# Kernel tuning notes

Hardware: AMD Instinct MI355X
Metric: run time of the kernel (lower is better)

Reference implementation:

```python
import math
import jax, jax.numpy as jnp
from jax import lax
import numpy as np

D_MODEL = 2048
BATCH = 4
SEQ = 4096
DEPTH = 4

MIX_WIDTH = D_MODEL // 2
N_BRANCH = 4
Q_BLOCK = 128
DA_QK_DIM = 64
DA_V_DIM = 2 * DA_QK_DIM
DA_HEADS = MIX_WIDTH // DA_V_DIM
HG_DK = 128
HG_DV = 128
HG_HEADS = MIX_WIDTH // HG_DK
HG_CHUNK = 64
RW_HEAD = 64
RW_HEADS = MIX_WIDTH // RW_HEAD
RW_W_RANK = 64
RW_A_RANK = 64
RW_V_RANK = 32
RW_LN_EPS = 64e-5
SB_DIM = 128
SB_HEADS = MIX_WIDTH // SB_DIM
REL_BUCKETS = 32
REL_MAX_DIST = 128
LN_EPS = 1e-5
RMS_EPS = 1e-6
DEEPNORM_ALPHA = (2 * DEPTH) ** 0.25
DEEPNORM_BETA = (8 * DEPTH) ** -0.25

RW_MIX = 3 * MIX_WIDTH + RW_W_RANK + RW_A_RANK
COL_SIZES = (
    DA_HEADS * 2 * DA_QK_DIM, DA_HEADS * 2 * DA_QK_DIM, DA_HEADS * DA_V_DIM, MIX_WIDTH,
    HG_HEADS * HG_DK, HG_HEADS * HG_DK, HG_HEADS * HG_DV, MIX_WIDTH,
    RW_MIX, MIX_WIDTH,
    SB_HEADS * SB_DIM, SB_HEADS * SB_DIM, SB_HEADS * SB_DIM, MIX_WIDTH,
    N_BRANCH * D_MODEL,
)
IN_COLS = sum(COL_SIZES)
SPLIT_POINTS = tuple(int(c) for c in np.cumsum(COL_SIZES)[:-1])
RW_SPLITS = (MIX_WIDTH, 2 * MIX_WIDTH, 3 * MIX_WIDTH, 3 * MIX_WIDTH + RW_W_RANK)
MERGE_SPLITS = tuple(D_MODEL * i for i in range(1, N_BRANCH))


def layer_norm(x, g, b, eps=LN_EPS):
    xf = x.astype(jnp.float32)
    mu = jnp.mean(xf, -1, keepdims=True)
    var = jnp.mean(jnp.square(xf - mu), -1, keepdims=True)
    return ((xf - mu) * lax.rsqrt(var + eps) * g + b).astype(x.dtype)


def rms_norm(x, g, eps=RMS_EPS):
    xf = x.astype(jnp.float32)
    return (xf * lax.rsqrt(jnp.mean(xf * xf, -1, keepdims=True) + eps) * g).astype(x.dtype)


def token_shift(z):
    return jnp.pad(z[:, :-1], ((0, 0), (1, 0), (0, 0)))


def t5_bucket(dist):
    max_exact = REL_BUCKETS // 2
    n = jnp.maximum(dist, 0)
    nf = jnp.maximum(n, 1).astype(jnp.float32)
    large = max_exact + (jnp.log(nf / max_exact) / math.log(REL_MAX_DIST / max_exact)
                         * (REL_BUCKETS - max_exact)).astype(jnp.int32)
    large = jnp.minimum(large, REL_BUCKETS - 1)
    return jnp.where(n < max_exact, n, large)


def diff_attention(q, k, v, rel_table, lam, subln_g, layer):
    B, S, H, _, Dk = q.shape
    Dv = v.shape[-1]
    lam_init = 0.8 - 0.6 * math.exp(-0.3 * layer)
    lamf = lam.astype(jnp.float32)
    lam_full = jnp.exp(jnp.sum(lamf[0] * lamf[1])) - jnp.exp(jnp.sum(lamf[2] * lamf[3])) + lam_init
    nb = S // Q_BLOCK
    qb = q.reshape(B, nb, Q_BLOCK, H, 2, Dk).transpose(1, 0, 2, 3, 4, 5)
    kpos = jnp.arange(S)
    scale = Dk ** -0.5

    def block(args):
        qi, bi = args
        qpos = bi * Q_BLOCK + jnp.arange(Q_BLOCK)
        dist = qpos[:, None] - kpos[None, :]
        bias = rel_table[t5_bucket(dist)].astype(jnp.float32).transpose(2, 0, 1)
        s = jnp.einsum('bqhmd,bkhmd->bhmqk', qi, k).astype(jnp.float32) * scale + bias[None, :, None]
        s = jnp.where((dist >= 0)[None, None, None], s, -jnp.inf)
        p = jax.nn.softmax(s, axis=-1)
        a = p[:, :, 0] - lam_full * p[:, :, 1]
        return jnp.einsum('bhqk,bkhd->bqhd', a.astype(v.dtype), v)

    o = lax.map(block, (qb, jnp.arange(nb)))
    o = o.transpose(1, 0, 2, 3, 4).reshape(B, S, H, Dv)
    o = rms_norm(o, subln_g) * (1.0 - lam_init)
    return o.reshape(B, S, H * Dv)


def hgrn2_chunked(q, log_f, k, i):
    B, S, H, Dk = q.shape
    Dv = i.shape[-1]
    nc = S // HG_CHUNK
    f32 = jnp.float32

    def to_chunks(t):
        return t.astype(f32).reshape(B, nc, HG_CHUNK, H, t.shape[-1]).transpose(1, 0, 3, 2, 4)

    causal = jnp.tril(jnp.ones((HG_CHUNK, HG_CHUNK), dtype=bool))[:, :, None]

    def step(state, xs):
        qc, lfc, kc, ic = xs
        b = jnp.cumsum(lfc, axis=2)
        inter = jnp.einsum('bhcd,bhde->bhce', qc * jnp.exp(b), state)
        diff = b[:, :, :, None, :] - b[:, :, None, :, :]
        decay = jnp.exp(jnp.where(causal, diff, -jnp.inf))
        scores = jnp.sum(qc[:, :, :, None, :] * decay * kc[:, :, None, :, :], axis=-1)
        intra = jnp.einsum('bhts,bhse->bhte', scores, ic)
        b_last = b[:, :, -1:, :]
        state = (jnp.exp(b_last[:, :, 0, :])[..., None] * state
                 + jnp.einsum('bhsd,bhse->bhde', kc * jnp.exp(b_last - b), ic))
        return state, inter + intra

    state0 = jnp.zeros((B, H, Dk, Dv), f32)
    _, o = lax.scan(step, state0, (to_chunks(q), to_chunks(log_f), to_chunks(k), to_chunks(i)))
    return o.transpose(1, 0, 3, 2, 4).reshape(B, S, H, Dv)


def rwkv7_scan(r, w, k, v, a, b):
    B, S, H, N = r.shape

    def step(state, xs):
        rt, wt, kt, vt, at, bt = xs
        sa = jnp.einsum('bhvk,bhk->bhv', state, at)
        state = state * wt[:, :, None, :] + sa[..., None] * bt[:, :, None, :] + vt[..., None] * kt[:, :, None, :]
        return state, jnp.einsum('bhvk,bhk->bhv', state, rt)

    xs = tuple(t.transpose(1, 0, 2, 3) for t in (r, w, k, v, a, b))
    _, o = lax.scan(step, jnp.zeros((B, H, N, N), jnp.float32), xs)
    return o.transpose(1, 0, 2, 3)


def rwkv7_branch(zm, zg, v_gate_logit, v_first, mu, w0, w2, a0, a2, k_k, k_a, r_k, lnx_g, lnx_b):
    B, S, _ = zm.shape
    dt = zm.dtype
    f32 = jnp.float32
    zm = (zm + (token_shift(zm) - zm) * mu).astype(f32)
    r, k, v, wd, ad = jnp.split(zm, RW_SPLITS, axis=-1)
    w_log = -jax.nn.softplus(-(w0 + jnp.tanh(wd) @ w2)) - 0.5
    decay = jnp.exp(-jnp.exp(w_log))
    a = jax.nn.sigmoid(a0 + ad @ a2)
    if v_first is None:
        v_first = v
    else:
        v = v + (v_first - v) * jax.nn.sigmoid(v_gate_logit.astype(f32))

    def hd(t):
        return t.reshape(B, S, RW_HEADS, RW_HEAD)

    kk = hd(k * k_k)
    kk = kk / jnp.maximum(jnp.sqrt(jnp.sum(kk * kk, -1, keepdims=True)), 1e-12)
    k = k * (1.0 + (a - 1.0) * k_a)
    rh, kh, vh, ah = hd(r), hd(k), hd(v), hd(a)
    o = rwkv7_scan(rh, hd(decay), kh, vh, -kk, kk * ah)
    mu_o = jnp.mean(o, -1, keepdims=True)
    var_o = jnp.mean(jnp.square(o - mu_o), -1, keepdims=True)
    g_h = lnx_g.reshape(RW_HEADS, RW_HEAD)
    b_h = lnx_b.reshape(RW_HEADS, RW_HEAD)
    o = (o - mu_o) * lax.rsqrt(var_o + RW_LN_EPS) * g_h + b_h
    o = o + jnp.sum(rh * kh * r_k, -1, keepdims=True) * vh
    y = o.reshape(B, S, MIX_WIDTH).astype(dt) * jax.nn.silu(zg)
    return y, v_first


def stick_breaking_attention(q, k, v):
    B, S, H, D = q.shape
    nb = S // Q_BLOCK
    qb = q.reshape(B, nb, Q_BLOCK, H, D).transpose(1, 0, 2, 3, 4)
    kpos = jnp.arange(S)
    scale = D ** -0.5

    def block(args):
        qi, bi = args
        qpos = bi * Q_BLOCK + jnp.arange(Q_BLOCK)
        strict = (qpos[:, None] > kpos[None, :])[None, None]
        z = jnp.einsum('bqhd,bkhd->bhqk', qi, k).astype(jnp.float32) * scale
        log_beta = jax.nn.log_sigmoid(z)
        log_keep = jnp.where(strict, jax.nn.log_sigmoid(-z), 0.0)
        between = lax.cumsum(log_keep, axis=3, reverse=True) - log_keep
        wgt = jnp.where(strict, jnp.exp(log_beta + between), 0.0)
        return jnp.einsum('bhqk,bkhd->bqhd', wgt.astype(v.dtype), v)

    o = lax.map(block, (qb, jnp.arange(nb)))
    return o.transpose(1, 0, 2, 3, 4).reshape(B, S, H * D)


def setup_inputs(seed: int = 0) -> dict:
    key = jax.random.key(seed)
    ks = jax.random.split(key, 32)
    nrm = jax.random.normal
    f32 = jnp.float32
    L1 = DEPTH - 1
    return {
        'x': nrm(ks[0], (BATCH, SEQ, D_MODEL), f32),
        'w_in': nrm(ks[1], (DEPTH, D_MODEL, IN_COLS), f32) * D_MODEL ** -0.5,
        'rel_bias': nrm(ks[2], (REL_BUCKETS, DA_HEADS), f32) * 0.5,
        'da_lambda': nrm(ks[3], (DEPTH, 4, DA_QK_DIM), f32) * 0.1,
        'da_subln': 1.0 + 0.02 * nrm(ks[4], (DEPTH, DA_V_DIM), f32),
        'hg_lower': nrm(ks[5], (DEPTH, HG_HEADS * HG_DK), f32) * 0.5,
        'hg_norm': 1.0 + 0.02 * nrm(ks[6], (DEPTH, HG_DV), f32),
        'rw_mu': jax.random.uniform(ks[7], (DEPTH, RW_MIX), f32),
        'rw_w0': jax.random.uniform(ks[8], (DEPTH, MIX_WIDTH), f32, -6.0, -1.0),
        'rw_w2': nrm(ks[9], (DEPTH, RW_W_RANK, MIX_WIDTH), f32) * 0.1 * RW_W_RANK ** -0.5,
        'rw_a0': nrm(ks[10], (DEPTH, MIX_WIDTH), f32) * 0.1,
        'rw_a2': nrm(ks[11], (DEPTH, RW_A_RANK, MIX_WIDTH), f32) * 0.5 * RW_A_RANK ** -0.5,
        'rw_v1': nrm(ks[12], (L1, D_MODEL, RW_V_RANK), f32) * D_MODEL ** -0.5,
        'rw_v_mu': jax.random.uniform(ks[13], (L1, RW_V_RANK), f32),
        'rw_v0': 1.0 + 0.1 * nrm(ks[14], (L1, MIX_WIDTH), f32),
        'rw_v2': nrm(ks[15], (L1, RW_V_RANK, MIX_WIDTH), f32) * 0.5 * RW_V_RANK ** -0.5,
        'rw_kk': 0.85 + 0.05 * nrm(ks[16], (DEPTH, MIX_WIDTH), f32),
        'rw_ka': 1.0 + 0.05 * nrm(ks[17], (DEPTH, MIX_WIDTH), f32),
        'rw_rk': nrm(ks[18], (DEPTH, RW_HEADS, RW_HEAD), f32) * 0.1,
        'rw_lnx_g': 1.0 + 0.02 * nrm(ks[19], (DEPTH, MIX_WIDTH), f32),
        'rw_lnx_b': 0.02 * nrm(ks[20], (DEPTH, MIX_WIDTH), f32),
        'w_branch': nrm(ks[21], (DEPTH, N_BRANCH, MIX_WIDTH, D_MODEL), f32) * MIX_WIDTH ** -0.5,
        'w_out': nrm(ks[22], (DEPTH, D_MODEL, D_MODEL), f32) * D_MODEL ** -0.5 * DEEPNORM_BETA,
        'ln_g': 1.0 + 0.02 * nrm(ks[23], (DEPTH, D_MODEL), f32),
        'ln_b': 0.02 * nrm(ks[24], (DEPTH, D_MODEL), f32),
    }


def reference(x, w_in, rel_bias, da_lambda, da_subln, hg_lower, hg_norm, rw_mu, rw_w0, rw_w2, rw_a0,
              rw_a2, rw_v1, rw_v_mu, rw_v0, rw_v2, rw_kk, rw_ka, rw_rk, rw_lnx_g, rw_lnx_b,
              w_branch, w_out, ln_g, ln_b):
    B, S, _ = x.shape
    f32 = jnp.float32
    lbs = jnp.cumsum(jax.nn.softmax(hg_lower.astype(f32), axis=0), axis=0)
    lbs = lbs - lbs[0:1]
    h = x
    v_first = None
    for l in range(DEPTH):
        z = h @ w_in[l]
        (a_q, a_k, a_v, a_g, h_q, h_f, h_i, h_g, r_mix, r_g,
         s_q, s_k, s_v, s_g, m_g) = jnp.split(z, SPLIT_POINTS, axis=-1)

        y_a = diff_attention(a_q.reshape(B, S, DA_HEADS, 2, DA_QK_DIM), a_k.reshape(B, S, DA_HEADS, 2, DA_QK_DIM),
                             a_v.reshape(B, S, DA_HEADS, DA_V_DIM), rel_bias, da_lambda[l], da_subln[l], l)
        y_a = y_a * jax.nn.silu(a_g)

        lb = lbs[l]
        zf = h_f.astype(f32)
# ... rest of the reference not shown
```

## Files before the change

### kernel.hip

```cpp
#ifdef EMU
#include "emu.h"
#else
#include <hip/hip_runtime.h>
#include <cstdio>
#include <cstdint>
#endif

#ifndef CFG_D_MODEL
#define CFG_D_MODEL 2048
#endif
#ifndef CFG_BATCH
#define CFG_BATCH 4
#endif
#ifndef CFG_SEQ
#define CFG_SEQ 4096
#endif
#ifndef CFG_DEPTH
#define CFG_DEPTH 4
#endif
constexpr int D = CFG_D_MODEL, NB = CFG_BATCH, S = CFG_SEQ, L = CFG_DEPTH, MIX = D / 2, M = NB * S;
constexpr int AH = MIX / 128, HH = MIX / 128, RH = MIX / 64, SH = MIX / 128;
constexpr int RW_MIX = 3 * MIX + 128;
constexpr int C_AQ = 0, C_AK = MIX, C_AV = 2 * MIX, C_AG = 3 * MIX, C_HQ = 4 * MIX, C_HF = 5 * MIX, C_HI = 6 * MIX, C_HG = 7 * MIX;
constexpr int C_RM = 8 * MIX, C_RG = C_RM + RW_MIX, C_SQ = C_RG + MIX, C_SK = C_SQ + MIX, C_SV = C_SK + MIX, C_SG = C_SV + MIX, C_MG = C_SG + MIX;
// ... 470 lines not shown
            float den = 0.f; for (int l = 0; l < L; ++l) den += expf(p->in[I_HGLOW][(size_t)l * MIX + c] - mx);
            float cum = 0.f; for (int l = 0; l < L; ++l) { if (l > 0) cum += expf(p->in[I_HGLOW][(size_t)l * MIX + c] - mx) / den;
                LB[(size_t)l * MIX + c] = cum; LB[(size_t)(L + l) * MIX + c] = (l > 0) ? logf(cum) : -1e30f; LB[(size_t)(2 * L + l) * MIX + c] = log1pf(-cum); } }
        for (int i = tid; i < AH * 132; i += 512) { const int h = i / 132, d = i % 132; const int bk = (d >= 128) ? 31 : t5_bucket(d); BT[i] = p->in[I_REL][bk * AH + h] * LOG2E; }
    }
}
constexpr int ATT_KSTR = 272, ATT_VSTR = 320;
constexpr int ATT_K_OFF = 0, ATT_V_OFF = 64 * ATT_KSTR, ATT_BUF = ATT_V_OFF + 64 * ATT_VSTR, ATT_BT_OFF = 2 * ATT_BUF, ATT_X_OFF = 0;
struct KVRegs { u32x4 k[2], v[2]; };
DI void load_kv(KVRegs& rg, const bf16_t* Z, size_t row0, int kcol, int vcol, int tid) {
#pragma unroll
    for (int i = 0; i < 2; ++i) { const int pc = tid + 512 * i, row = pc >> 4, c16 = pc & 15;
        rg.k[i] = *(const u32x4*)(Z + (row0 + row) * ZLD + kcol + c16 * 8);
        rg.v[i] = *(const u32x4*)(Z + (row0 + row) * ZLD + vcol + c16 * 8); }
}
DI void store_kv(const KVRegs& rg, lptr lds, int tid) {
#pragma unroll
    for (int i = 0; i < 2; ++i) { const int pc = tid + 512 * i, row = pc >> 4, c16 = pc & 15;
        *(LAS u32x4*)(lds + ATT_K_OFF + row * ATT_KSTR + c16 * 16) = rg.k[i];
        *(LAS u32x4*)(lds + ATT_V_OFF + row * ATT_VSTR + c16 * 16) = rg.v[i]; }
}
DI void pv_acc(f32x16 (&o)[4], const f32x16& pt, lptr lds, int kh, int lane) {
    const int hh = lane >> 5, gsub = (lane >> 4) & 1, i16 = lane & 15, qq = i16 >> 2, pp = i16 & 3;
#pragma unroll
    for (int s = 0; s < 2; ++s) {
        const bf16x8 pb = pack8(pt[8 * s], pt[8 * s + 1], pt[8 * s + 2], pt[8 * s + 3], pt[8 * s + 4], pt[8 * s + 5], pt[8 * s + 6], pt[8 * s + 7]);
        const lptr vrow = lds + ATT_V_OFF + (32 * kh + 16 * s + 4 * hh + qq) * ATT_VSTR + gsub * 32 + pp * 8;
#pragma unroll
        for (int db = 0; db < 4; ++db) {
            const s16x4 lo = TR_READ(vrow + db * 64), hi = TR_READ(vrow + 8 * ATT_VSTR + db * 64);
            o[db] = MFMA32(cat4(lo, hi), pb, o[db]); }
    }
}
DI void phase_att_a(KP p, int layer, lptr lds, int unit) {
    const int tid = TID(), lane = tid & 63, wid = RFL(tid >> 6), r = lane & 31, hh = lane >> 5;
    constexpr int NQB = S / 128;
    const int qb = NQB - 1 - (unit / (NB * AH)), bh = unit % (NB * AH), h = bh % AH, b = bh / AH;
    const int mp = wid & 1, qs = wid >> 1, q0 = qb * 128, qw0 = q0 + 32 * qs, q = qw0 + r;
    const bf16_t* Z = (const bf16_t*)(p->ws + WS_Z); const size_t rowb = (size_t)b * S;
    const float* LAM = (const float*)(p->ws + SM_LAM); const float lam_full = LAM[layer], lam_init = LAM[L + layer];
    LAS float* BT = (LAS float*)(lds + ATT_BT_OFF);
    __syncthreads();
    if (tid < 132) BT[tid] = ((const float*)(p->ws + SM_BT))[h * 132 + tid];
    bf16x8 qf[4];
    { const bf16_t* qp = Z + (rowb + q) * ZLD + C_AQ + h * 128 + mp * 64 + 8 * hh; const float qsc = 0.125f * LOG2E;
#pragma unroll
      for (int ds = 0; ds < 4; ++ds) { const u32x4 w = *(const u32x4*)(qp + 16 * ds);
          qf[ds] = pack8(bflo(w.x) * qsc, bfhi(w.x) * qsc, bflo(w.y) * qsc, bfhi(w.y) * qsc, bflo(w.z) * qsc, bfhi(w.z) * qsc, bflo(w.w) * qsc, bfhi(w.w) * qsc); } }
    f32x16 o[4];
#pragma unroll
    for (int db = 0; db < 4; ++db)
#pragma unroll
        for (int i = 0; i < 16; ++i) o[db][i] = 0.f;
    float mrun = -INFINITY, lrun = 0.f;
    const int nkt = (q0 + 128) / 64;
    KVRegs rg; load_kv(rg, Z, rowb, C_AK + h * 128, C_AV + h * 128, tid);
    store_kv(rg, lds, tid);
    if (nkt > 1) load_kv(rg, Z, rowb + 64, C_AK + h * 128, C_AV + h * 128, tid);
    __syncthreads();
    for (int kt = 0; kt < nkt; ++kt) {
        const int k0 = kt * 64; const lptr buf = lds + (kt & 1) * ATT_BUF;
        if (kt + 1 < nkt) store_kv(rg, lds + ((kt + 1) & 1) * ATT_BUF, tid);
        if (kt + 2 < nkt) load_kv(rg, Z, rowb + k0 + 128, C_AK + h * 128, C_AV + h * 128, tid);
        if (k0 <= qw0 + 31) {
            const bool two = (k0 + 32 <= qw0 + 31);
            const bool far = (qw0 - (k0 + 63) >= 128);
            const float cinit = far ? BT[128] : 0.f;
            f32x16 sc0, sc1;
#pragma unroll
            for (int i = 0; i < 16; ++i) { sc0[i] = cinit; sc1[i] = cinit; }
#pragma unroll
            for (int ds = 0; ds < 4; ++ds) { sc0 = MFMA32(*(const LAS bf16x8*)(buf + ATT_K_OFF + r * ATT_KSTR + mp * 128 + ds * 32 + hh * 16), qf[ds], sc0);
                if (two) sc1 = MFMA32(*(const LAS bf16x8*)(buf + ATT_K_OFF + (32 + r) * ATT_KSTR + mp * 128 + ds * 32 + hh * 16), qf[ds], sc1); }
            if (!far) {
#pragma unroll
                for (int i = 0; i < 16; ++i) { const int d0 = q - (k0 + crow(i, hh)), d1 = d0 - 32; const int i0 = d0 < 0 ? 0 : (d0 > 128 ? 128 : d0), i1 = d1 < 0 ? 0 : (d1 > 128 ? 128 : d1);
                    sc0[i] = (d0 < 0) ? -INFINITY : sc0[i] + BT[i0]; sc1[i] = (d1 < 0 || !two) ? -INFINITY : sc1[i] + BT[i1]; }
            }
            float mx = fmaxf(sc0[0], sc1[0]);
#pragma unroll
            for (int i = 1; i < 16; ++i) mx = fmaxf(mx, fmaxf(sc0[i], sc1[i]));
            mx = fmaxf(mx, __shfl_xor(mx, 32));
            const float mnew = fmaxf(mrun, mx), alpha = ex2(mrun - mnew);
            float sum = 0.f;
#pragma unroll
            for (int i = 0; i < 16; ++i) { const float e0 = ex2(sc0[i] - mnew), e1 = ex2(sc1[i] - mnew); sc0[i] = e0; sc1[i] = e1; sum += e0 + e1; }
            sum += __shfl_xor(sum, 32);
            lrun = lrun * alpha + sum; mrun = mnew;
            if (ANY(alpha != 1.f)) {
#pragma unroll
                for (int db = 0; db < 4; ++db)
#pragma unroll
                    for (int i = 0; i < 16; ++i) o[db][i] *= alpha; }
            pv_acc(o, sc0, buf, 0, lane); if (two) pv_acc(o, sc1, buf, 1, lane);
        }
        __syncthreads();
// ... 47 lines not shown
    f32x16 o[4];
#pragma unroll
    for (int db = 0; db < 4; ++db)
#pragma unroll
        for (int i = 0; i < 16; ++i) o[db][i] = 0.f;
    float carry = 0.f;
    const int kt_hi = (q0 + 255) / 64;
    __syncthreads();
    KVRegs rg; load_kv(rg, Z, rowb + (size_t)kt_hi * 64, C_SK + h * 128, C_SV + h * 128, tid);
    store_kv(rg, lds + (kt_hi & 1) * ATT_BUF, tid);
    if (kt_hi > 0) load_kv(rg, Z, rowb + (size_t)(kt_hi - 1) * 64, C_SK + h * 128, C_SV + h * 128, tid);
    __syncthreads();
    for (int kt = kt_hi; kt >= 0; --kt) {
        const int k0 = kt * 64; const lptr buf = lds + (kt & 1) * ATT_BUF;
        if (kt > 0) store_kv(rg, lds + ((kt - 1) & 1) * ATT_BUF, tid);
        if (kt > 1) load_kv(rg, Z, rowb + k0 - 128, C_SK + h * 128, C_SV + h * 128, tid);
        if (k0 < qw0 + 31) {
#pragma unroll 1
            for (int kh = 1; kh >= 0; --kh) {
                if (k0 + 32 * kh >= qw0 + 31) continue;
                f32x16 z;
#pragma unroll
                for (int i = 0; i < 16; ++i) z[i] = 0.f;
#pragma unroll
                for (int ds = 0; ds < 8; ++ds) { const bf16x8 a = *(const LAS bf16x8*)(buf + ATT_K_OFF + (32 * kh + r) * ATT_KSTR + ds * 32 + hh * 16); z = MFMA32(a, qf[ds], z); }
                f32x16 lk; float gsum[4];
#pragma unroll
                for (int g = 0; g < 4; ++g) { gsum[g] = 0.f;
#pragma unroll
                    for (int e = 0; e < 4; ++e) { const int i = 4 * g + e; const bool valid = (k0 + 32 * kh + crow(i, hh)) < q; const float sp = fsoftplus(z[i]);
                        lk[i] = valid ? -sp : 0.f; z[i] = valid ? (z[i] - sp) : -INFINITY; gsum[g] += lk[i]; } }
                float og[4];
#pragma unroll
                for (int g = 0; g < 4; ++g) og[g] = __shfl_xor(gsum[g], 32);
                float suf[4]; float run = 0.f;
#pragma unroll
                for (int g = 3; g >= 0; --g) {
                    if (hh == 1) { suf[g] = run; run += gsum[g] + og[g]; }
                    else { suf[g] = run + og[g]; run += gsum[g] + og[g]; }
                }
#pragma unroll
                for (int g = 0; g < 4; ++g) { float inner = 0.f;
#pragma unroll
                    for (int e = 3; e >= 0; --e) { const int i = 4 * g + e; const float between = carry + suf[g] + inner; inner += lk[i]; z[i] = ex2((z[i] + between) * LOG2E); } }
                carry += run;
                pv_acc(o, z, buf, kh, lane);
            }
        }
// ... 11 lines not shown
#pragma unroll
        for (int g = 0; g < 4; ++g) { const int d = 32 * db + 8 * g + 4 * hh; const u32x2 gw = *(const u32x2*)(gp + d);
            u32x2 w; w.x = pk2(o[db][4 * g] * fsilu(bflo(gw.x)), o[db][4 * g + 1] * fsilu(bfhi(gw.x)));
            w.y = pk2(o[db][4 * g + 2] * fsilu(bflo(gw.y)), o[db][4 * g + 3] * fsilu(bfhi(gw.y)));
            *(u32x2*)(yp + d) = w; }
}
constexpr int HG_STR = 144;
constexpr int HG_QT = 0, HG_KT = 128 * HG_STR, HG_IT = 2 * 128 * HG_STR, HG_SC = 3 * 128 * HG_STR, HG_VEC = HG_SC + 64 * HG_STR;
DI bf16x8 hg_trfrag(lptr img, int col0, int dbase, int lane) {
    const int g = lane >> 4, i16 = lane & 15, qq = i16 >> 2, pp = i16 & 3;
    const lptr a = img + (dbase + 4 * g + qq) * HG_STR + (col0 + 4 * pp) * 2;
    return cat4(TR_READ(a), TR_READ(a + 16 * HG_STR));
}
constexpr int HG_NC = S / 64, HG_NCH = NB * HH * HG_NC;
DI void phase_hg_local(KP p, int layer, lptr lds, int unit) {
    const int tid = TID(), lane = tid & 63, wid = RFL(tid >> 6), g = lane >> 4, c16 = lane & 15;
    const int c = unit % HG_NC, bh = unit / HG_NC, h = bh % HH, b = bh / HH;
    const bf16_t* Z = (const bf16_t*)(p->ws + WS_Z); const size_t row0 = (size_t)b * S + (size_t)c * 64;
    const float* LBp = (const float*)(p->ws + SM_LB);
    LAS float* EBD = (LAS float*)(lds + HG_VEC); LAS float* QTOT = EBD + 128;
    const int ch = tid & 127, tq = tid >> 7;
    const float lb = LBp[(size_t)layer * MIX + h * 128 + ch], loglb = LBp[(size_t)(L + layer) * MIX + h * 128 + ch], log1m = LBp[(size_t)(2 * L + layer) * MIX + h * 128 + ch];
    __syncthreads();
    float bl[16], qv[16], kv[16], iv[16];
    { const bf16_t* zp = Z + (row0 + 16 * tq) * ZLD + h * 128 + ch; float run = 0.f;
#pragma unroll
      for (int t = 0; t < 16; ++t) { const float zq = bf2f(zp[(size_t)t * ZLD + C_HQ]), zf = bf2f(zp[(size_t)t * ZLD + C_HF]); iv[t] = bf2f(zp[(size_t)t * ZLD + C_HI]);
          const float ls = -fsoftplus(-zf);
          float lf; if (lb > 0.f) { const float a_ = loglb, b_ = log1m + ls, mx = fmaxf(a_, b_); lf = mx + flog(fexp(a_ - mx) + fexp(b_ - mx)); } else lf = ls;
          run += lf; bl[t] = run; qv[t] = zq; kv[t] = (1.f - lb) * fexp(ls - zf); }
      QTOT[tq * 128 + ch] = run; }
    __syncthreads();
    { const float t0 = QTOT[ch], t1 = QTOT[128 + ch], t2 = QTOT[256 + ch], t3 = QTOT[384 + ch];
      const float pre = (tq > 0 ? t0 : 0.f) + (tq > 1 ? t1 : 0.f) + (tq > 2 ? t2 : 0.f), bref = t0 + t1, blast = bref + t2 + t3;
      unsigned qw[8], kw[8], iw[8];
#pragma unroll
      for (int t = 0; t < 16; t += 2) { const float b0 = pre + bl[t] - bref, b1 = pre + bl[t + 1] - bref;
          qw[t >> 1] = pk2(qv[t] * fexp(b0), qv[t + 1] * fexp(b1)); kw[t >> 1] = pk2(kv[t] * fexp(-b0), kv[t + 1] * fexp(-b1)); iw[t >> 1] = pk2(iv[t], iv[t + 1]); }
      LAS u32x4* dq = (LAS u32x4*)(lds + HG_QT + ch * HG_STR + tq * 32); dq[0] = (u32x4){qw[0], qw[1], qw[2], qw[3]}; dq[1] = (u32x4){qw[4], qw[5], qw[6], qw[7]};
      LAS u32x4* dk = (LAS u32x4*)(lds + HG_KT + ch * HG_STR + tq * 32); dk[0] = (u32x4){kw[0], kw[1], kw[2], kw[3]}; dk[1] = (u32x4){kw[4], kw[5], kw[6], kw[7]};
      LAS u32x4* di = (LAS u32x4*)(lds + HG_IT + ch * HG_STR + tq * 32); di[0] = (u32x4){iw[0], iw[1], iw[2], iw[3]}; di[1] = (u32x4){iw[4], iw[5], iw[6], iw[7]};
      if (tq == 0) { float* VE = (float*)(p->ws + WS_HGVE) + (size_t)unit * 256; VE[ch] = fexp(bref); VE[128 + ch] = fexp(blast); EBD[ch] = fexp(blast - bref); } }
    __syncthreads();
#pragma unroll
    for (int k2 = 0; k2 < 2; ++k2) { const int ti = 2 * wid + k2, tb = ti >> 2, sb = ti & 3;
        f32x4 acc = (f32x4){0.f, 0.f, 0.f, 0.f};
        if (sb <= tb) {
#pragma unroll
            for (int dp = 0; dp < 4; ++dp) acc = MFMA16(hg_trfrag(lds + HG_QT, 16 * tb, 32 * dp, lane), hg_trfrag(lds + HG_KT, 16 * sb, 32 * dp, lane), acc); }
        const int s = 16 * sb + c16;
// ... 25 lines not shown
    for (int db = 0; db < 8; ++db) st[db] = (f32x4){0.f, 0.f, 0.f, 0.f};
    const float* VE0 = (const float*)(p->ws + WS_HGVE) + (size_t)unit * HG_NC * 256;
    const f32x4* DS0 = (const f32x4*)(p->ws + WS_HGDS) + ((size_t)unit * HG_NC * 8 + wid) * 8 * 64 + lane;
    bf16x8* SF0 = (bf16x8*)(p->ws + WS_HGSF) + ((size_t)unit * HG_NC * 8 + wid) * 4 * 64 + lane;
    f32x4 ds[8], el[8], er[8];
#pragma unroll
    for (int db = 0; db < 8; ++db) { ds[db] = DS0[db * 64]; el[db] = *(const f32x4*)(VE0 + 128 + 16 * db + 4 * g); er[db] = *(const f32x4*)(VE0 + 16 * db + 4 * g); }
    for (int c = 0; c < HG_NC; ++c) {
        const int cn = (c + 1 < HG_NC) ? c + 1 : c;
        f32x4 dsn[8], eln[8], ern[8];
#pragma unroll
        for (int db = 0; db < 8; ++db) { dsn[db] = DS0[((size_t)cn * 8 * 8 + db) * 64]; eln[db] = *(const f32x4*)(VE0 + (size_t)cn * 256 + 128 + 16 * db + 4 * g); ern[db] = *(const f32x4*)(VE0 + (size_t)cn * 256 + 16 * db + 4 * g); }
#pragma unroll
        for (int dp = 0; dp < 4; ++dp) { const f32x4 a0 = st[2 * dp] * er[2 * dp], a1 = st[2 * dp + 1] * er[2 * dp + 1];
            SF0[((size_t)c * 8 * 4 + dp) * 64] = pack8(a0[0], a0[1], a0[2], a0[3], a1[0], a1[1], a1[2], a1[3]); }
#pragma unroll
        for (int db = 0; db < 8; ++db) { st[db] = el[db] * st[db] + ds[db]; ds[db] = dsn[db]; el[db] = eln[db]; er[db] = ern[db]; }
    }
}
DI void phase_hg_out(KP p, int layer, lptr lds, int unit) {
    const int tid = TID(), lane = tid & 63, wid = RFL(tid >> 6), g = lane >> 4, c16 = lane & 15;
    const int c = unit % HG_NC, bh = unit / HG_NC, h = bh % HH, b = bh / HH;
    const bf16_t* Z = (const bf16_t*)(p->ws + WS_Z); const size_t row0 = (size_t)b * S + (size_t)c * 64;
    LAS float* PS = (LAS float*)(lds + HG_VEC);
    const float gnorm = p->in[I_HGNORM][(size_t)layer * 128 + 16 * wid + c16];
    const bf16x8* QF = (const bf16x8*)(p->ws + WS_HGQF) + (size_t)unit * 16 * 64 + lane;
    const bf16x8* SF = (const bf16x8*)(p->ws + WS_HGSF) + ((size_t)unit * 8 + wid) * 4 * 64 + lane;
    const f32x4* IN = (const f32x4*)(p->ws + WS_HGIN) + ((size_t)unit * 8 + wid) * 4 * 64 + lane;
    bf16x8 sf[4];
#pragma unroll
    for (int dp = 0; dp < 4; ++dp) sf[dp] = SF[dp * 64];
    f32x4 ot[4];
#pragma unroll
    for (int tb = 0; tb < 4; ++tb) { f32x4 acc = IN[tb * 64];
#pragma unroll
        for (int dp = 0; dp < 4; ++dp) acc = MFMA16(QF[(tb * 4 + dp) * 64], sf[dp], acc);
        ot[tb] = acc; }
    if (c == 0 && g == 0) { const float* OEX = (const float*)(p->ws + WS_OEX) + (size_t)bh * FX_T * 128 + 16 * wid + c16;
#pragma unroll
        for (int e = 0; e < FX_T; ++e) ot[0][e] = OEX[e * 128]; }
    __syncthreads();
#pragma unroll
    for (int tb = 0; tb < 4; ++tb)
#pragma unroll
        for (int e = 0; e < 4; ++e) { float v = ot[tb][e] * ot[tb][e]; v += __shfl_xor(v, 1); v += __shfl_xor(v, 2); v += __shfl_xor(v, 4); v += __shfl_xor(v, 8);
            if (c16 == 0) PS[wid * 64 + 16 * tb + 4 * g + e] = v; }
    __syncthreads();
    const int e_col = h * 128 + 16 * wid + c16;
#pragma unroll
    for (int tb = 0; tb < 4; ++tb)
#pragma unroll
        for (int e = 0; e < 4; ++e) { const int t = 16 * tb + 4 * g + e; float ss = 0.f;
#pragma unroll
            for (int w = 0; w < 8; ++w) ss += PS[w * 64 + t];
            const float gate = bf2f(Z[(row0 + t) * ZLD + C_HG + e_col]);
            ((bf16_t*)(p->ws + WS_Y))[(row0 + t) * (4 * MIX) + 1 * MIX + e_col] = f2bf(ot[tb][e] * frsq(ss * (1.f / 128.f) + RMS_EPS) * gnorm * fsilu(gate)); }
}
constexpr int RC_GT = 0, RC_SL = 8192, RC_RH = 16384, RC_OL = 18432, RC_GAM = 22528, RC_BYTES = 22784;
constexpr int RC_NSUB = S / 16;
DI bf16x8 frag4_lds(lptr p) { const u32x2 w = *(const LAS u32x2*)p; u32x4 o; o.x = w.x; o.y = w.y; o.z = 0u; o.w = 0u; return __builtin_bit_cast(bf16x8, o); }
DI bf16x8 frag4_acc(const f32x4& x) { u32x4 o; o.x = pk2(x[0], x[1]); o.y = pk2(x[2], x[3]); o.z = 0u; o.w = 0u; return __builtin_bit_cast(bf16x8, o); }
DI float gbf(const bf16_t* p) { return bf2f(*p); }
DI void rw_local_item(KP p, int layer, lptr wl, int item, int lane) {
    const int j = item % RC_NSUB, bh = item / RC_NSUB, hd = bh % RH, b = bh / RH, g = lane >> 4, c16 = lane & 15;
    const int t0 = 16 * j; const size_t m0 = (size_t)b * S + t0;
    unsigned char* rec = p->ws + WS_RC + (size_t)item * RC_BYTES;
    const bf16_t* Z = (const bf16_t*)(p->ws + WS_Z); const float* mu = p->in[I_MU] + (size_t)layer * RW_MIX;
    bf16x8 xw[2], xa[2], xv; xv = (bf16x8){0, 0, 0, 0, 0, 0, 0, 0};
    { const bf16_t* cur = Z + (m0 + c16) * ZLD; const bool hp = (t0 + c16) > 0; const bf16_t* prv = hp ? cur - ZLD : cur;
#pragma unroll
      for (int ks = 0; ks < 2; ++ks) { const int jj = 32 * ks + 8 * g;
          const u32x4 cw = *(const u32x4*)(cur + C_RM + 3 * MIX + jj), ca = *(const u32x4*)(cur + C_RM + 3 * MIX + 64 + jj); u32x4 pw = (u32x4){0u, 0u, 0u, 0u}, pa = pw;
          if (hp) { pw = *(const u32x4*)(prv + C_RM + 3 * MIX + jj); pa = *(const u32x4*)(prv + C_RM + 3 * MIX + 64 + jj); }
          const f32x4 m0v = *(const f32x4*)(mu + 3 * MIX + jj), m1v = *(const f32x4*)(mu + 3 * MIX + jj + 4), n0v = *(const f32x4*)(mu + 3 * MIX + 64 + jj), n1v = *(const f32x4*)(mu + 3 * MIX + 64 + jj + 4);
#define LRP(c, q, m) ((c) + ((q) - (c)) * (m))
          xw[ks] = pack8(tanhf(LRP(bflo(cw.x), bflo(pw.x), m0v[0])), tanhf(LRP(bfhi(cw.x), bfhi(pw.x), m0v[1])), tanhf(LRP(bflo(cw.y), bflo(pw.y), m0v[2])), tanhf(LRP(bfhi(cw.y), bfhi(pw.y), m0v[3])),
                         tanhf(LRP(bflo(cw.z), bflo(pw.z), m1v[0])), tanhf(LRP(bfhi(cw.z), bfhi(pw.z), m1v[1])), tanhf(LRP(bflo(cw.w), bflo(pw.w), m1v[2])), tanhf(LRP(bfhi(cw.w), bfhi(pw.w), m1v[3])));
          xa[ks] = pack8(LRP(bflo(ca.x), bflo(pa.x), n0v[0]), LRP(bfhi(ca.x), bfhi(pa.x), n0v[1]), LRP(bflo(ca.y), bflo(pa.y), n0v[2]), LRP(bfhi(ca.y), bfhi(pa.y), n0v[3]),
                         LRP(bflo(ca.z), bflo(pa.z), n1v[0]), LRP(bfhi(ca.z), bfhi(pa.z), n1v[1]), LRP(bflo(ca.w), bflo(pa.w), n1v[2]), LRP(bfhi(ca.w), bfhi(pa.w), n1v[3])); }
      if (layer > 0) { const float* vmu = p->in[I_VMU] + (size_t)(layer - 1) * 32 + 8 * g; const u32x4 cv = *(const u32x4*)(cur + C_VD + 8 * g); u32x4 pv = (u32x4){0u, 0u, 0u, 0u}; if (hp) pv = *(const u32x4*)(prv + C_VD + 8 * g);
          const f32x4 m0v = *(const f32x4*)vmu, m1v = *(const f32x4*)(vmu + 4);
          xv = pack8(LRP(bflo(cv.x), bflo(pv.x), m0v[0]), LRP(bfhi(cv.x), bfhi(pv.x), m0v[1]), LRP(bflo(cv.y), bflo(pv.y), m0v[2]), LRP(bfhi(cv.y), bfhi(pv.y), m0v[3]),
                     LRP(bflo(cv.z), bflo(pv.z), m1v[0]), LRP(bfhi(cv.z), bfhi(pv.z), m1v[1]), LRP(bflo(cv.w), bflo(pv.w), m1v[2]), LRP(bfhi(cv.w), bfhi(pv.w), m1v[3])); }
#undef LRP
    }
    const bf16_t* W2T = (const bf16_t*)(p->ws + SM_W2T) + (size_t)layer * MIX * 64; const bf16_t* A2T = (const bf16_t*)(p->ws + SM_A2T) + (size_t)layer * MIX * 64;
    const bf16_t* V2T = (const bf16_t*)(p->ws + SM_V2T) + (size_t)layer * MIX * 32;
    const bf16_t* zg = Z + (m0 + 4 * g) * ZLD + C_RM + hd * 64 + c16; const bool hpg = (t0 + 4 * g) > 0;
    float ssq[4] = {0.f, 0.f, 0.f, 0.f};
#pragma unroll
    for (int cb = 0; cb < 4; ++cb) { const int ch = hd * 64 + 16 * cb + c16; const float mk = mu[MIX + ch], kk0 = p->in[I_KK][(size_t)layer * MIX + ch]; float pk = hpg ? gbf(zg - ZLD + MIX + 16 * cb) : 0.f;
#pragma unroll
        for (int e = 0; e < 4; ++e) { const float ck = gbf(zg + (size_t)e * ZLD + MIX + 16 * cb), kk = (ck + (pk - ck) * mk) * kk0; ssq[e] += kk * kk; pk = ck; } }
#pragma unroll
    for (int e = 0; e < 4; ++e) { float s = ssq[e]; s += __shfl_xor(s, 1); s += __shfl_xor(s, 2); s += __shfl_xor(s, 4); s += __shfl_xor(s, 8); ssq[e] = 1.f / fmaxf(sqrtf(s), 1e-12f); }
    float bon[4] = {0.f, 0.f, 0.f, 0.f};
#pragma unroll 1
    for (int cb = 0; cb < 4; ++cb) { const int chl = 16 * cb + c16, ch = hd * 64 + chl; const f32x4 z4 = (f32x4){0.f, 0.f, 0.f, 0.f};
        f32x4 lw = z4, la = z4, lv = z4;
#pragma unroll
        for (int ks = 0; ks < 2; ++ks) { lw = MFMA16(xw[ks], *(const bf16x8*)(W2T + (size_t)ch * 64 + 32 * ks + 8 * g), lw); la = MFMA16(xa[ks], *(const bf16x8*)(A2T + (size_t)ch * 64 + 32 * ks + 8 * g), la); }
        if (layer > 0) lv = MFMA16(xv, *(const bf16x8*)(V2T + (size_t)ch * 32 + 8 * g), lv);
        const float mr = mu[ch], mk = mu[MIX + ch], mv = mu[2 * MIX + ch];
        const float w0 = p->in[I_W0][(size_t)layer * MIX + ch], a0 = p->in[I_A0][(size_t)layer * MIX + ch], kk0 = p->in[I_KK][(size_t)layer * MIX + ch], ka = p->in[I_KA][(size_t)layer * MIX + ch];
        const float rk = p->in[I_RK][(size_t)layer * MIX + ch], v0 = p->in[I_V0][(size_t)(layer > 0 ? layer - 1 : 0) * MIX + ch];
        const bf16_t* zc = zg + 16 * cb;
        float pr = 0.f, pk = 0.f, pv = 0.f; if (hpg) { pr = gbf(zc - ZLD); pk = gbf(zc - ZLD + MIX); pv = gbf(zc - ZLD + 2 * MIX); }
        float rr[4], lg[4], k2[4], vv[4], kn[4], aa[4];
#pragma unroll
        for (int e = 0; e < 4; ++e) { const int tl = 4 * g + e, tq = t0 + tl; const float cr = gbf(zc + (size_t)e * ZLD), ck = gbf(zc + (size_t)e * ZLD + MIX), cv = gbf(zc + (size_t)e * ZLD + 2 * MIX);
            rr[e] = cr + (pr - cr) * mr; const float k = ck + (pk - ck) * mk; float v = cv + (pv - cv) * mv; pr = cr; pk = ck; pv = cv;
            const float wlog = -fsoftplus(-(w0 + lw[e])) - 0.5f; aa[e] = fsigmoid(a0 + la[e]);
            float* VF = (float*)(p->ws + WS_VF) + (m0 + tl) * MIX + ch;
            if (layer == 0) { if (tq >= FX_T) *VF = v; } else { const float vf = *VF; v = v + (vf - v) * fsigmoid(v0 + lv[e]); }
            if (tq >= FX_T) ((float*)(p->ws + WS_VV))[(m0 + tl) * MIX + ch] = v;
            kn[e] = k * kk0 * ssq[e]; k2[e] = k * (1.f + (aa[e] - 1.f) * ka); vv[e] = v; lg[e] = -fexp(wlog);
            bon[e] += rr[e] * k2[e] * rk; }
        float pre[4]; pre[0] = lg[0]; pre[1] = pre[0] + lg[1]; pre[2] = pre[1] + lg[2]; pre[3] = pre[2] + lg[3];
        const float G0 = __shfl(pre[3], c16), G1 = __shfl(pre[3], 16 + c16), G2 = __shfl(pre[3], 32 + c16), G3 = __shfl(pre[3], 48 + c16);
        const float P = (g > 0 ? G0 : 0.f) + (g > 1 ? G1 : 0.f) + (g > 2 ? G2 : 0.f), tot = (G0 + G1) + (G2 + G3), gC = fexp(tot);
        if (g == 0) ((float*)(rec + RC_GAM))[chl] = gC;
        float av[4], bv[4], kv[4];
#pragma unroll
        for (int e = 0; e < 4; ++e) { const float lwt = P + pre[e], gt = fexp(lwt), gp = fexp(lwt - lg[e]), gi = fexp(-lwt); const int t = 4 * g + e;
            av[e] = -kn[e] * gp; bv[e] = kn[e] * aa[e] * gi; kv[e] = k2[e] * gi;
            *(LAS bf16_t*)(wl + t * 128 + chl * 2) = f2bf(av[e]); *(LAS bf16_t*)(wl + 2048 + t * 128 + chl * 2) = f2bf(rr[e] * gt);
            *(LAS bf16_t*)(wl + 4096 + t * 128 + chl * 2) = f2bf(bv[e]); *(LAS bf16_t*)(wl + 6144 + t * 128 + chl * 2) = f2bf(kv[e]); }
        *(LAS u32x2*)(wl + 8192 + chl * 32 + 8 * g) = (u32x2){pk2(av[0], av[1]), pk2(av[2], av[3])}; *(LAS u32x2*)(wl + 10240 + chl * 32 + 8 * g) = (u32x2){pk2(vv[0], vv[1]), pk2(vv[2], vv[3])};
        *(LAS u32x2*)(wl + 12288 + chl * 32 + 8 * g) = (u32x2){pk2(bv[0] * gC, bv[1] * gC), pk2(bv[2] * gC, bv[3] * gC)}; *(LAS u32x2*)(wl + 14336 + chl * 32 + 8 * g) = (u32x2){pk2(kv[0] * gC, kv[1] * gC), pk2(kv[2] * gC, kv[3] * gC)}; }
#pragma unroll
    for (int e = 0; e < 4; ++e) { float bs = bon[e]; bs += __shfl_xor(bs, 1); bs += __shfl_xor(bs, 2); bs += __shfl_xor(bs, 4); bs += __shfl_xor(bs, 8);
        if (c16 == 0 && t0 + 4 * g + e >= FX_T) ((float*)(p->ws + WS_BON))[(m0 + 4 * g + e) * RH + hd] = bs; }
    WAVE_SYNC();
    f32x4 nab = (f32x4){0.f, 0.f, 0.f, 0.f}, nak = nab, mrb = nab, mrk = nab;
#pragma unroll
    for (int ks = 0; ks < 2; ++ks) { const int off = c16 * 128 + (32 * ks + 8 * g) * 2;
        const bf16x8 fa = *(const LAS bf16x8*)(wl + off), fr = *(const LAS bf16x8*)(wl + 2048 + off), fb = *(const LAS bf16x8*)(wl + 4096 + off), fk = *(const LAS bf16x8*)(wl + 6144 + off);
        nab = MFMA16(fa, fb, nab); nak = MFMA16(fa, fk, nak); mrb = MFMA16(fr, fb, mrb); mrk = MFMA16(fr, fk, mrk); }
    f32x4 rt[4];
#pragma unroll
    for (int cb = 0; cb < 4; ++cb)
#pragma unroll
        for (int e = 0; e < 4; ++e) rt[cb][e] = bf2f(*(const LAS bf16_t*)(wl + 2048 + (4 * g + e) * 128 + (16 * cb + c16) * 2));
    WAVE_SYNC();
#pragma unroll
    for (int e = 0; e < 4; ++e) { const int t = 4 * g + e, i = c16;
        *(LAS float*)(wl + (t * 16 + i) * 4) = (i < t) ? nab[e] : 0.f;
// ... 444 lines not shown
```

Before: 13.17 ms.

## Batch LDS fragment loads before MFMAs, stage HGRN inputs in LDS, cheapen transcendentals

Attention score and PV loops now load all K/V fragments into registers before a scheduling fence, then issue the MFMAs back to back. HGRN gate inputs are staged through LDS with coalesced 16-byte loads instead of strided scalar global reads. The HGRN output norm is restructured around an LDS transpose with vectorized gate and output access. The RWKV path swaps tanhf for an exp-based tanh, replaces per-step exps with a reuse chain plus a reciprocal, and unrolls the channel-block loop by 2. The cost is higher register pressure and possible precision drift in the approximations.

```diff
diff --git a/kernel.hip b/kernel.hip
--- a/kernel.hip
+++ b/kernel.hip
@@ -516,15 +516,17 @@
 }
 DI void pv_acc(f32x16 (&o)[4], const f32x16& pt, lptr lds, int kh, int lane) {
     const int hh = lane >> 5, gsub = (lane >> 4) & 1, i16 = lane & 15, qq = i16 >> 2, pp = i16 & 3;
-#pragma unroll
-    for (int s = 0; s < 2; ++s) {
-        const bf16x8 pb = pack8(pt[8 * s], pt[8 * s + 1], pt[8 * s + 2], pt[8 * s + 3], pt[8 * s + 4], pt[8 * s + 5], pt[8 * s + 6], pt[8 * s + 7]);
-        const lptr vrow = lds + ATT_V_OFF + (32 * kh + 16 * s + 4 * hh + qq) * ATT_VSTR + gsub * 32 + pp * 8;
-#pragma unroll
-        for (int db = 0; db < 4; ++db) {
-            const s16x4 lo = TR_READ(vrow + db * 64), hi = TR_READ(vrow + 8 * ATT_VSTR + db * 64);
-            o[db] = MFMA32(cat4(lo, hi), pb, o[db]); }
-    }
+    bf16x8 vf[2][4];
+#pragma unroll
+    for (int s = 0; s < 2; ++s) { const lptr vrow = lds + ATT_V_OFF + (32 * kh + 16 * s + 4 * hh + qq) * ATT_VSTR + gsub * 32 + pp * 8;
+#pragma unroll
+        for (int db = 0; db < 4; ++db) vf[s][db] = cat4(TR_READ(vrow + db * 64), TR_READ(vrow + 8 * ATT_VSTR + db * 64)); }
+    const bf16x8 pb0 = pack8(pt[0], pt[1], pt[2], pt[3], pt[4], pt[5], pt[6], pt[7]), pb1 = pack8(pt[8], pt[9], pt[10], pt[11], pt[12], pt[13], pt[14], pt[15]);
+    SCHED_FENCE();
+#pragma unroll
+    for (int db = 0; db < 4; ++db) o[db] = MFMA32(vf[0][db], pb0, o[db]);
+#pragma unroll
+    for (int db = 0; db < 4; ++db) o[db] = MFMA32(vf[1][db], pb1, o[db]);
 }
 DI void phase_att_a(KP p, int layer, lptr lds, int unit) {
     const int tid = TID(), lane = tid & 63, wid = RFL(tid >> 6), r = lane & 31, hh = lane >> 5;
@@ -563,9 +565,12 @@
             f32x16 sc0, sc1;
 #pragma unroll
             for (int i = 0; i < 16; ++i) { sc0[i] = cinit; sc1[i] = cinit; }
-#pragma unroll
-            for (int ds = 0; ds < 4; ++ds) { sc0 = MFMA32(*(const LAS bf16x8*)(buf + ATT_K_OFF + r * ATT_KSTR + mp * 128 + ds * 32 + hh * 16), qf[ds], sc0);
-                if (two) sc1 = MFMA32(*(const LAS bf16x8*)(buf + ATT_K_OFF + (32 + r) * ATT_KSTR + mp * 128 + ds * 32 + hh * 16), qf[ds], sc1); }
+            { bf16x8 kf0[4], kf1[4];
+#pragma unroll
+              for (int ds = 0; ds < 4; ++ds) { kf0[ds] = *(const LAS bf16x8*)(buf + ATT_K_OFF + r * ATT_KSTR + mp * 128 + ds * 32 + hh * 16); kf1[ds] = *(const LAS bf16x8*)(buf + ATT_K_OFF + (32 + r) * ATT_KSTR + mp * 128 + ds * 32 + hh * 16); }
+              SCHED_FENCE();
+#pragma unroll
+              for (int ds = 0; ds < 4; ++ds) { sc0 = MFMA32(kf0[ds], qf[ds], sc0); if (two) sc1 = MFMA32(kf1[ds], qf[ds], sc1); } }
             if (!far) {
 #pragma unroll
                 for (int i = 0; i < 16; ++i) { const int d0 = q - (k0 + crow(i, hh)), d1 = d0 - 32; const int i0 = d0 < 0 ? 0 : (d0 > 128 ? 128 : d0), i1 = d1 < 0 ? 0 : (d1 > 128 ? 128 : d1);
@@ -659,8 +664,12 @@
                 f32x16 z;
 #pragma unroll
                 for (int i = 0; i < 16; ++i) z[i] = 0.f;
-#pragma unroll
-                for (int ds = 0; ds < 8; ++ds) { const bf16x8 a = *(const LAS bf16x8*)(buf + ATT_K_OFF + (32 * kh + r) * ATT_KSTR + ds * 32 + hh * 16); z = MFMA32(a, qf[ds], z); }
+                { bf16x8 kf[8];
+#pragma unroll
+                  for (int ds = 0; ds < 8; ++ds) kf[ds] = *(const LAS bf16x8*)(buf + ATT_K_OFF + (32 * kh + r) * ATT_KSTR + ds * 32 + hh * 16);
+                  SCHED_FENCE();
+#pragma unroll
+                  for (int ds = 0; ds < 8; ++ds) z = MFMA32(kf[ds], qf[ds], z); }
                 f32x16 lk; float gsum[4];
 #pragma unroll
                 for (int g = 0; g < 4; ++g) { gsum[g] = 0.f;
@@ -718,10 +727,15 @@
     const int ch = tid & 127, tq = tid >> 7;
     const float lb = LBp[(size_t)layer * MIX + h * 128 + ch], loglb = LBp[(size_t)(L + layer) * MIX + h * 128 + ch], log1m = LBp[(size_t)(2 * L + layer) * MIX + h * 128 + ch];
     __syncthreads();
+    constexpr int HG_ST = 73728, HG_STR2 = 784;
+#pragma unroll
+    for (int i = 0; i < 6; ++i) { const int pc = tid + 512 * i, row = pc / 48, c = pc % 48;
+        *(LAS u32x4*)(lds + HG_ST + row * HG_STR2 + c * 16) = *(const u32x4*)(Z + (row0 + row) * ZLD + C_HQ + (c >> 4) * MIX + h * 128 + (c & 15) * 8); }
+    __syncthreads();
     float bl[16], qv[16], kv[16], iv[16];
-    { const bf16_t* zp = Z + (row0 + 16 * tq) * ZLD + h * 128 + ch; float run = 0.f;
-#pragma unroll
-      for (int t = 0; t < 16; ++t) { const float zq = bf2f(zp[(size_t)t * ZLD + C_HQ]), zf = bf2f(zp[(size_t)t * ZLD + C_HF]); iv[t] = bf2f(zp[(size_t)t * ZLD + C_HI]);
+    { const lptr zp = lds + HG_ST + (16 * tq) * HG_STR2 + ch * 2; float run = 0.f;
+#pragma unroll
+      for (int t = 0; t < 16; ++t) { const float zq = bf2f(*(const LAS bf16_t*)(zp + t * HG_STR2)), zf = bf2f(*(const LAS bf16_t*)(zp + t * HG_STR2 + 256)); iv[t] = bf2f(*(const LAS bf16_t*)(zp + t * HG_STR2 + 512));
           const float ls = -fsoftplus(-zf);
           float lf; if (lb > 0.f) { const float a_ = loglb, b_ = log1m + ls, mx = fmaxf(a_, b_); lf = mx + flog(fexp(a_ - mx) + fexp(b_ - mx)); } else lf = ls;
           run += lf; bl[t] = run; qv[t] = zq; kv[t] = (1.f - lb) * fexp(ls - zf); }
@@ -793,8 +807,6 @@
     const int tid = TID(), lane = tid & 63, wid = RFL(tid >> 6), g = lane >> 4, c16 = lane & 15;
     const int c = unit % HG_NC, bh = unit / HG_NC, h = bh % HH, b = bh / HH;
     const bf16_t* Z = (const bf16_t*)(p->ws + WS_Z); const size_t row0 = (size_t)b * S + (size_t)c * 64;
-    LAS float* PS = (LAS float*)(lds + HG_VEC);
-    const float gnorm = p->in[I_HGNORM][(size_t)layer * 128 + 16 * wid + c16];
     const bf16x8* QF = (const bf16x8*)(p->ws + WS_HGQF) + (size_t)unit * 16 * 64 + lane;
     const bf16x8* SF = (const bf16x8*)(p->ws + WS_HGSF) + ((size_t)unit * 8 + wid) * 4 * 64 + lane;
     const f32x4* IN = (const f32x4*)(p->ws + WS_HGIN) + ((size_t)unit * 8 + wid) * 4 * 64 + lane;
@@ -810,28 +822,31 @@
     if (c == 0 && g == 0) { const float* OEX = (const float*)(p->ws + WS_OEX) + (size_t)bh * FX_T * 128 + 16 * wid + c16;
 #pragma unroll
         for (int e = 0; e < FX_T; ++e) ot[0][e] = OEX[e * 128]; }
+    LAS float* OT = (LAS float*)lds;
     __syncthreads();
 #pragma unroll
     for (int tb = 0; tb < 4; ++tb)
 #pragma unroll
-        for (int e = 0; e < 4; ++e) { float v = ot[tb][e] * ot[tb][e]; v += __shfl_xor(v, 1); v += __shfl_xor(v, 2); v += __shfl_xor(v, 4); v += __shfl_xor(v, 8);
-            if (c16 == 0) PS[wid * 64 + 16 * tb + 4 * g + e] = v; }
-    __syncthreads();
-    const int e_col = h * 128 + 16 * wid + c16;
-#pragma unroll
-    for (int tb = 0; tb < 4; ++tb)
-#pragma unroll
-        for (int e = 0; e < 4; ++e) { const int t = 16 * tb + 4 * g + e; float ss = 0.f;
-#pragma unroll
-            for (int w = 0; w < 8; ++w) ss += PS[w * 64 + t];
-            const float gate = bf2f(Z[(row0 + t) * ZLD + C_HG + e_col]);
-            ((bf16_t*)(p->ws + WS_Y))[(row0 + t) * (4 * MIX) + 1 * MIX + e_col] = f2bf(ot[tb][e] * frsq(ss * (1.f / 128.f) + RMS_EPS) * gnorm * fsilu(gate)); }
+        for (int e = 0; e < 4; ++e) OT[(16 * tb + 4 * g + e) * 132 + 16 * wid + c16] = ot[tb][e];
+    __syncthreads();
+    { const int t = tid >> 3, e0 = (tid & 7) * 16; float x[16]; float ss = 0.f;
+#pragma unroll
+      for (int q = 0; q < 4; ++q) { const f32x4 v = *(const LAS f32x4*)(OT + t * 132 + e0 + 4 * q); x[4 * q] = v[0]; x[4 * q + 1] = v[1]; x[4 * q + 2] = v[2]; x[4 * q + 3] = v[3]; ss += (v[0] * v[0] + v[1] * v[1]) + (v[2] * v[2] + v[3] * v[3]); }
+      ss += __shfl_xor(ss, 1); ss += __shfl_xor(ss, 2); ss += __shfl_xor(ss, 4);
+      const float rinv = frsq(ss * (1.f / 128.f) + RMS_EPS); const float* gn = p->in[I_HGNORM] + (size_t)layer * 128 + e0;
+      const bf16_t* gp = Z + (row0 + t) * ZLD + C_HG + h * 128 + e0; bf16_t* yp = (bf16_t*)(p->ws + WS_Y) + (row0 + t) * (4 * MIX) + 1 * MIX + h * 128 + e0;
+#pragma unroll
+      for (int q = 0; q < 2; ++q) { const u32x4 gw = *(const u32x4*)(gp + 8 * q); const f32x4 n0 = *(const f32x4*)(gn + 8 * q), n1 = *(const f32x4*)(gn + 8 * q + 4); u32x4 w;
+          w.x = pk2(x[8 * q] * rinv * n0[0] * fsilu(bflo(gw.x)), x[8 * q + 1] * rinv * n0[1] * fsilu(bfhi(gw.x))); w.y = pk2(x[8 * q + 2] * rinv * n0[2] * fsilu(bflo(gw.y)), x[8 * q + 3] * rinv * n0[3] * fsilu(bfhi(gw.y)));
+          w.z = pk2(x[8 * q + 4] * rinv * n1[0] * fsilu(bflo(gw.z)), x[8 * q + 5] * rinv * n1[1] * fsilu(bfhi(gw.z))); w.w = pk2(x[8 * q + 6] * rinv * n1[2] * fsilu(bflo(gw.w)), x[8 * q + 7] * rinv * n1[3] * fsilu(bfhi(gw.w)));
+          *(u32x4*)(yp + 8 * q) = w; } }
 }
 constexpr int RC_GT = 0, RC_SL = 8192, RC_RH = 16384, RC_OL = 18432, RC_GAM = 22528, RC_BYTES = 22784;
 constexpr int RC_NSUB = S / 16;
 DI bf16x8 frag4_lds(lptr p) { const u32x2 w = *(const LAS u32x2*)p; u32x4 o; o.x = w.x; o.y = w.y; o.z = 0u; o.w = 0u; return __builtin_bit_cast(bf16x8, o); }
 DI bf16x8 frag4_acc(const f32x4& x) { u32x4 o; o.x = pk2(x[0], x[1]); o.y = pk2(x[2], x[3]); o.z = 0u; o.w = 0u; return __builtin_bit_cast(bf16x8, o); }
 DI float gbf(const bf16_t* p) { return bf2f(*p); }
+DI float ftanh(float x) { return 1.f - 2.f * frcp(1.f + fexp(2.f * x)); }
 DI void rw_local_item(KP p, int layer, lptr wl, int item, int lane) {
     const int j = item % RC_NSUB, bh = item / RC_NSUB, hd = bh % RH, b = bh / RH, g = lane >> 4, c16 = lane & 15;
     const int t0 = 16 * j; const size_t m0 = (size_t)b * S + t0;
@@ -845,8 +860,8 @@
           if (hp) { pw = *(const u32x4*)(prv + C_RM + 3 * MIX + jj); pa = *(const u32x4*)(prv + C_RM + 3 * MIX + 64 + jj); }
           const f32x4 m0v = *(const f32x4*)(mu + 3 * MIX + jj), m1v = *(const f32x4*)(mu + 3 * MIX + jj + 4), n0v = *(const f32x4*)(mu + 3 * MIX + 64 + jj), n1v = *(const f32x4*)(mu + 3 * MIX + 64 + jj + 4);
 #define LRP(c, q, m) ((c) + ((q) - (c)) * (m))
-          xw[ks] = pack8(tanhf(LRP(bflo(cw.x), bflo(pw.x), m0v[0])), tanhf(LRP(bfhi(cw.x), bfhi(pw.x), m0v[1])), tanhf(LRP(bflo(cw.y), bflo(pw.y), m0v[2])), tanhf(LRP(bfhi(cw.y), bfhi(pw.y), m0v[3])),
-                         tanhf(LRP(bflo(cw.z), bflo(pw.z), m1v[0])), tanhf(LRP(bfhi(cw.z), bfhi(pw.z), m1v[1])), tanhf(LRP(bflo(cw.w), bflo(pw.w), m1v[2])), tanhf(LRP(bfhi(cw.w), bfhi(pw.w), m1v[3])));
+          xw[ks] = pack8(ftanh(LRP(bflo(cw.x), bflo(pw.x), m0v[0])), ftanh(LRP(bfhi(cw.x), bfhi(pw.x), m0v[1])), ftanh(LRP(bflo(cw.y), bflo(pw.y), m0v[2])), ftanh(LRP(bfhi(cw.y), bfhi(pw.y), m0v[3])),
+                         ftanh(LRP(bflo(cw.z), bflo(pw.z), m1v[0])), ftanh(LRP(bfhi(cw.z), bfhi(pw.z), m1v[1])), ftanh(LRP(bflo(cw.w), bflo(pw.w), m1v[2])), ftanh(LRP(bfhi(cw.w), bfhi(pw.w), m1v[3])));
           xa[ks] = pack8(LRP(bflo(ca.x), bflo(pa.x), n0v[0]), LRP(bfhi(ca.x), bfhi(pa.x), n0v[1]), LRP(bflo(ca.y), bflo(pa.y), n0v[2]), LRP(bfhi(ca.y), bfhi(pa.y), n0v[3]),
                          LRP(bflo(ca.z), bflo(pa.z), n1v[0]), LRP(bfhi(ca.z), bfhi(pa.z), n1v[1]), LRP(bflo(ca.w), bflo(pa.w), n1v[2]), LRP(bfhi(ca.w), bfhi(pa.w), n1v[3])); }
       if (layer > 0) { const float* vmu = p->in[I_VMU] + (size_t)(layer - 1) * 32 + 8 * g; const u32x4 cv = *(const u32x4*)(cur + C_VD + 8 * g); u32x4 pv = (u32x4){0u, 0u, 0u, 0u}; if (hp) pv = *(const u32x4*)(prv + C_VD + 8 * g);
@@ -866,7 +881,7 @@
 #pragma unroll
     for (int e = 0; e < 4; ++e) { float s = ssq[e]; s += __shfl_xor(s, 1); s += __shfl_xor(s, 2); s += __shfl_xor(s, 4); s += __shfl_xor(s, 8); ssq[e] = 1.f / fmaxf(sqrtf(s), 1e-12f); }
     float bon[4] = {0.f, 0.f, 0.f, 0.f};
-#pragma unroll 1
+#pragma unroll 2
     for (int cb = 0; cb < 4; ++cb) { const int chl = 16 * cb + c16, ch = hd * 64 + chl; const f32x4 z4 = (f32x4){0.f, 0.f, 0.f, 0.f};
         f32x4 lw = z4, la = z4, lv = z4;
 #pragma unroll
@@ -892,8 +907,9 @@
         const float P = (g > 0 ? G0 : 0.f) + (g > 1 ? G1 : 0.f) + (g > 2 ? G2 : 0.f), tot = (G0 + G1) + (G2 + G3), gC = fexp(tot);
         if (g == 0) ((float*)(rec + RC_GAM))[chl] = gC;
         float av[4], bv[4], kv[4];
-#pragma unroll
-        for (int e = 0; e < 4; ++e) { const float lwt = P + pre[e], gt = fexp(lwt), gp = fexp(lwt - lg[e]), gi = fexp(-lwt); const int t = 4 * g + e;
+        float gprev = fexp(P);
+#pragma unroll
+        for (int e = 0; e < 4; ++e) { const float lwt = P + pre[e], gt = fexp(lwt), gp = gprev, gi = frcp(gt); gprev = gt; const int t = 4 * g + e;
             av[e] = -kn[e] * gp; bv[e] = kn[e] * aa[e] * gi; kv[e] = k2[e] * gi;
             *(LAS bf16_t*)(wl + t * 128 + chl * 2) = f2bf(av[e]); *(LAS bf16_t*)(wl + 2048 + t * 128 + chl * 2) = f2bf(rr[e] * gt);
             *(LAS bf16_t*)(wl + 4096 + t * 128 + chl * 2) = f2bf(bv[e]); *(LAS bf16_t*)(wl + 6144 + t * 128 + chl * 2) = f2bf(kv[e]); }
```

Result: faster. 12.67 ms (-3.8%).
